# Kernel optimization log

Hardware: AMD Instinct MI355X
Metric: run time of the kernel (lower is better)

The kernel has to match this reference:

```python
import functools
import jax, jax.numpy as jnp
from jax import lax


D_MODEL = 1024
BATCH = 16
SEQ = 2048
DEPTH = 2

GRID_W = 64
CTX_LEN = 256
N_MIXERS = 2
N_MOD = 6
EPS = 1e-6
GLA_HEADS = 4
GLA_KEY_DIM = D_MODEL // 2
GLA_VAL_DIM = D_MODEL
GLA_HEAD_K = GLA_KEY_DIM // GLA_HEADS
GLA_HEAD_V = GLA_VAL_DIM // GLA_HEADS
GLA_GATE_RANK = 16
GLA_GATE_TAU = 16.0
GLA_CHUNK = 64
GLA_IN_DIM = 2 * GLA_KEY_DIM + 2 * GLA_VAL_DIM + 2 * GLA_GATE_RANK
SC_DIM = D_MODEL
CONV_WIDTH = 3
FFN_HIDDEN = 5 * D_MODEL // 2


def rmsnorm(x, gain):
    x32 = x.astype(jnp.float32)
    y = x32 * lax.rsqrt(jnp.mean(x32 * x32, axis=-1, keepdims=True) + EPS)
    return y.astype(x.dtype) * gain


def modulate(x, gain, shift, scale):
    return rmsnorm(x, gain) * (1 + scale) + shift


def dwconv3(u, w, axis):
    n = u.shape[axis]
    pad = [(0, 0)] * u.ndim
    pad[axis] = (1, 1)
    up = jnp.pad(u, pad)
    out = lax.slice_in_dim(up, 0, n, axis=axis) * w[0]
    for tap in range(1, CONV_WIDTH):
        out = out + lax.slice_in_dim(up, tap, tap + n, axis=axis) * w[tap]
    return out


def conv_grid(u, w, rows, axis):
    b, t, ch = u.shape
    return dwconv3(u.reshape(b, rows, GRID_W, ch), w, axis).reshape(b, t, ch)


def conv_seq(u, w):
    return dwconv3(u, w, 1)


def heads(t, dh):
    return t.reshape(t.shape[0], t.shape[1], -1, dh)


def gla_log_decay(a_low, w_a2, b_a):
    z = (a_low @ w_a2 + b_a).astype(jnp.float32)
    return heads(jax.nn.log_sigmoid(z) / GLA_GATE_TAU, GLA_HEAD_K)


def gla_scan(q, k, v, log_a, s0):
    bsz, t, nh, _ = q.shape
    dv = v.shape[-1]
    n = t // GLA_CHUNK

    def to_chunks(a):
        return a.astype(jnp.float32).reshape(bsz, n, GLA_CHUNK, nh, a.shape[-1]).transpose(1, 0, 3, 2, 4)

    xs = tuple(to_chunks(a) for a in (q, k, v, log_a))
    mask = jnp.tril(jnp.ones((GLA_CHUNK, GLA_CHUNK), dtype=bool))

    def step(s, inp):
        qi, ki, vi, gi = inp
        bcum = jnp.cumsum(gi, axis=-2)
        b_last = bcum[..., -1:, :]
        q_s = qi * jnp.exp(bcum)
        k_s = ki * jnp.exp(-bcum)
        k_d = ki * jnp.exp(b_last - bcum)
        att = jnp.where(mask, jnp.einsum('bhik,bhjk->bhij', q_s, k_s), 0.0)
        o = jnp.einsum('bhik,bhkv->bhiv', q_s, s) + jnp.einsum('bhij,bhjv->bhiv', att, vi)
        s_new = jnp.exp(b_last[..., 0, :])[..., None] * s + jnp.einsum('bhjk,bhjv->bhkv', k_d, vi)
        return s_new, o

    s_fin, oc = lax.scan(step, s0.astype(jnp.float32), xs)
    o = oc.transpose(1, 0, 3, 2, 4).reshape(bsz, t, nh, dv)
    return o, s_fin


def gla_state(k, v, log_a):
    bcum = jnp.cumsum(log_a, axis=1)
    k_d = k.astype(jnp.float32) * jnp.exp(bcum[:, -1:] - bcum)
    return jnp.einsum('bthk,bthv->bhkv', k_d, v.astype(jnp.float32))


def gla_split_cols(p):
    kt, vt, r = GLA_KEY_DIM, GLA_VAL_DIM, GLA_GATE_RANK
    return jnp.split(p, [kt, 2 * kt, 2 * kt + vt, 2 * kt + 2 * vt, 2 * kt + 2 * vt + r], axis=-1)


def gla_mixer(h, w_in, w_a2, b_a, head_gain, w_out, s0_f, s0_b):
    q, k, v, g, a_f, a_b = gla_split_cols(h @ w_in)
    q = heads(q, GLA_HEAD_K) * (GLA_HEAD_K ** -0.5)
    k = heads(k, GLA_HEAD_K)
    v = heads(v, GLA_HEAD_V)
    la_f = gla_log_decay(a_f, w_a2[0], b_a[0])
    la_b = gla_log_decay(a_b, w_a2[1], b_a[1])
    o_f, s_f = gla_scan(q, k, v, la_f, s0_f)
    flip = functools.partial(jnp.flip, axis=1)
    o_b, s_b = gla_scan(flip(q), flip(k), flip(v), flip(la_b), s0_b)
    o = o_f + flip(o_b)
    o = o * lax.rsqrt(jnp.mean(o * o, axis=-1, keepdims=True) + EPS)
    o = (o.astype(h.dtype) * head_gain).reshape(h.shape[0], h.shape[1], GLA_VAL_DIM)
    return (o * jax.nn.silu(g)) @ w_out, s_f, s_b


def gla_context_states(h, w_in, w_a2, b_a):
    kt, vt = GLA_KEY_DIM, GLA_VAL_DIM
    k, v = jnp.split(h @ w_in[:, kt:2 * kt + vt], [kt], axis=-1)
    a_f, a_b = jnp.split(h @ w_in[:, 2 * kt + 2 * vt:], 2, axis=-1)
    k = heads(k, GLA_HEAD_K)
    v = heads(v, GLA_HEAD_V)
    s_f = gla_state(k, v, gla_log_decay(a_f, w_a2[0], b_a[0]))
    s_b = gla_state(jnp.flip(k, 1), jnp.flip(v, 1), jnp.flip(gla_log_decay(a_b, w_a2[1], b_a[1]), 1))
    return s_f, s_b


def short_conv_mixer(h, w_in, conv_w, w_out, conv_fn):
    bg, cg, v = jnp.split(h @ w_in, 3, axis=-1)
    return (bg * conv_fn(cg * v, conv_w)) @ w_out


def conv_ffn(h, w_up, conv_w, conv_b, w_down, conv_fn):
    u = conv_fn(h @ w_up, conv_w) + conv_b
    a, gt = jnp.split(u, 2, axis=-1)
    return (a * jax.nn.silu(gt)) @ w_down


def setup_inputs(seed: int = 0) -> dict:
    key = jax.random.key(seed)
    ks = jax.random.split(key, 24)
    n_a = (DEPTH + N_MIXERS - 1) // N_MIXERS
    n_b = DEPTH // N_MIXERS
    f32 = jnp.float32

    def nrm(k, shape, scale):
        return jax.random.normal(k, shape, f32) * scale

    return {
        'x': nrm(ks[0], (BATCH, SEQ, D_MODEL), 1.0),
        'c': nrm(ks[1], (BATCH, D_MODEL), 1.0),
        'ctx': nrm(ks[2], (BATCH, CTX_LEN, D_MODEL), 1.0),
        'c_ctx': nrm(ks[3], (D_MODEL,), 1.0),
        'ada_w': nrm(ks[4], (DEPTH, D_MODEL, N_MOD * D_MODEL), 0.5 * D_MODEL ** -0.5),
        'ada_b': nrm(ks[5], (DEPTH, N_MOD * D_MODEL), 0.02),
        'norm_mix': 1.0 + nrm(ks[6], (DEPTH, D_MODEL), 0.02),
        'norm_ffn': 1.0 + nrm(ks[7], (DEPTH, D_MODEL), 0.02),
        'gla_w_in': nrm(ks[8], (n_a, D_MODEL, GLA_IN_DIM), D_MODEL ** -0.5),
        'gla_w_a2': nrm(ks[9], (n_a, 2, GLA_GATE_RANK, GLA_KEY_DIM), GLA_GATE_RANK ** -0.5),
        'gla_b_a': nrm(ks[10], (n_a, 2, GLA_KEY_DIM), 0.1),
        'gla_head_norm': 1.0 + nrm(ks[11], (n_a, GLA_HEAD_V), 0.02),
        'gla_w_out': nrm(ks[12], (n_a, GLA_VAL_DIM, D_MODEL), GLA_VAL_DIM ** -0.5),
        'sc_w_in': nrm(ks[13], (n_b, D_MODEL, 3 * SC_DIM), D_MODEL ** -0.5),
        'sc_conv_w': nrm(ks[14], (n_b, CONV_WIDTH, SC_DIM), CONV_WIDTH ** -0.5),
        'sc_w_out': nrm(ks[15], (n_b, SC_DIM, D_MODEL), SC_DIM ** -0.5),
        'ffn_w_up': nrm(ks[16], (DEPTH, D_MODEL, 2 * FFN_HIDDEN), D_MODEL ** -0.5),
        'ffn_conv_w': nrm(ks[17], (DEPTH, CONV_WIDTH, 2 * FFN_HIDDEN), CONV_WIDTH ** -0.5),
        'ffn_conv_b': nrm(ks[18], (DEPTH, 2 * FFN_HIDDEN), 0.02),
        'ffn_w_down': nrm(ks[19], (DEPTH, FFN_HIDDEN, D_MODEL), FFN_HIDDEN ** -0.5),
        'final_norm': 1.0 + nrm(ks[20], (D_MODEL,), 0.02),
    }


def reference(x, c, ctx, c_ctx, ada_w, ada_b, norm_mix, norm_ffn, gla_w_in, gla_w_a2, gla_b_a,
              gla_head_norm, gla_w_out, sc_w_in, sc_conv_w, sc_w_out, ffn_w_up, ffn_conv_w,
              ffn_conv_b, ffn_w_down, final_norm):
    rows = x.shape[1] // GRID_W
    conv_lat_rows = functools.partial(conv_grid, rows=rows, axis=2)
    conv_lat_cols = functools.partial(conv_grid, rows=rows, axis=1)
    h, hc = x, ctx
    sc, scc = jax.nn.silu(c), jax.nn.silu(c_ctx)
    for i in range(DEPTH):
        mixer, j = i % N_MIXERS, i // N_MIXERS
        ctx_later = any(l % N_MIXERS == 0 for l in range(i + 1, DEPTH))
        m = [t[:, None, :] for t in jnp.split(sc @ ada_w[i] + ada_b[i], N_MOD, axis=-1)]
        need_ctx = (mixer == 0) or ctx_later
        if need_ctx:
            mc = jnp.split(scc @ ada_w[i] + ada_b[i], N_MOD, axis=-1)
            hnc = modulate(hc, norm_mix[i], mc[0], mc[1])
        hn = modulate(h, norm_mix[i], m[0], m[1])
        if mixer == 0:
            if ctx_later:
                zero = jnp.zeros((hc.shape[0], GLA_HEADS, GLA_HEAD_K, GLA_HEAD_V), jnp.float32)
                yc, s_f, s_b = gla_mixer(hnc, gla_w_in[j], gla_w_a2[j], gla_b_a[j], gla_head_norm[j],
                                         gla_w_out[j], zero, zero)
            else:
                s_f, s_b = gla_context_states(hnc, gla_w_in[j], gla_w_a2[j], gla_b_a[j])
            y, _, _ = gla_mixer(hn, gla_w_in[j], gla_w_a2[j], gla_b_a[j], gla_head_norm[j],
                                gla_w_out[j], s_f, s_b)
        else:
            y = short_conv_mixer(hn, sc_w_in[j], sc_conv_w[j], sc_w_out[j], conv_lat_rows)
            if ctx_later:
                yc = short_conv_mixer(hnc, sc_w_in[j], sc_conv_w[j], sc_w_out[j], conv_seq)
        h = h + m[2] * y
        h = h + m[5] * conv_ffn(modulate(h, norm_ffn[i], m[3], m[4]), ffn_w_up[i], ffn_conv_w[i],
                                ffn_conv_b[i], ffn_w_down[i], conv_lat_cols)
        if ctx_later:
            hc = hc + mc[2] * yc
            hc = hc + mc[5] * conv_ffn(modulate(hc, norm_ffn[i], mc[3], mc[4]), ffn_w_up[i],
                                       ffn_conv_w[i], ffn_conv_b[i], ffn_w_down[i], conv_seq)
    return rmsnorm(h, final_norm)
```

## Files before the change

kernel.hip:

```cpp
#include <hip/hip_runtime.h>
#include <hip/hip_cooperative_groups.h>
#include <cstdio>
#include <cstdint>
namespace cg = cooperative_groups;
namespace pg8 {
#define PG8_LAS __attribute__((address_space(3)))
typedef unsigned short bf16_t;
typedef short bf16x8 __attribute__((ext_vector_type(8)));
typedef float f32x4 __attribute__((ext_vector_type(4)));
typedef unsigned u32x4 __attribute__((ext_vector_type(4)));
constexpr int BM = 256, BK = 64, HALF = 128, HTB = HALF * BK * 2  , STAGE_BYTES = 8 * HTB, NXCD = 8, WGM = 8;

__host__ __device__ __forceinline__ int lds_byte(int r, int c) { const int st = (r >> 4) * 2 + (c >> 5), rr = r & 15, cc = c & 31, ob = rr * 64 + cc * 2; return st * 1024 + (ob ^ (((ob >> 9) & 1) << 5)); }
__host__ __device__ __forceinline__ void stage_rc(int b, int& R, int& C) { const int st = b / 1024, sb = b % 1024, swz = sb ^ (((sb >> 9) & 1) << 5); R = (st >> 1) * 16 + swz / 64; C = (st & 1) * 32 + (swz % 64) / 2; }
__host__ __device__ __forceinline__ int perm32(int rho) { const int n = rho >> 4, i = rho & 15; return 8 * (i >> 2) + 4 * n + (i & 3); }

struct Unit { int pm, pn; };
struct Gemm { const bf16_t* A; const bf16_t* Bt; int M, N, K; };

struct StaticOrder {
    int nM, nN, nwg, G, c;
    __host__ __device__ void init(int M, int N, int G_, int c_) { nM = M / BM; nN = N / BM; nwg = nM * nN; G = G_; c = c_; }
    __host__ __device__ bool next(int i, Unit& u) const {
        const long L = (long)i * G + c; if (L >= nwg) return false;
        int wgid = (int)L; { const int q = nwg / NXCD, r = nwg % NXCD, xcd = wgid % NXCD, off = wgid / NXCD; wgid = (xcd < r ? xcd * (q + 1) : r * (q + 1) + (xcd - r) * q) + off; }
        const int nig = WGM * nN, gid = wgid / nig, fm = gid * WGM, gsz = (nM - fm) < WGM ? (nM - fm) : WGM;
        u.pm = fm + ((wgid % nig) % gsz); u.pn = (wgid % nig) / gsz; return true;
    }
    __device__ __forceinline__ void a_ready(const Unit&) const {}
    __device__ __forceinline__ void done(const Unit&) const {}
};


__device__ __forceinline__ unsigned cvt_pk_bf16(float lo, float hi) { unsigned r; asm volatile("v_cvt_pk_bf16_f32 %0, %1, %2" : "=v"(r) : "v"(lo), "v"(hi)); return r; }

struct EpiBf16 {
    static constexpr bool PERM = true, AFTER_DRAIN = false;
    bf16_t* O; int ldc;
    __device__ __forceinline__ void operator()(const f32x4 (&acc)[2][2][4][2], const Unit& u, int wr, int wc, int fr, int fq) const {
        const int row0 = u.pm * BM + wr * 64 + fr; const int col0 = u.pn * BM + wc * 32 + 8 * fq;
#pragma unroll
        for (int ai = 0; ai < 2; ++ai)
#pragma unroll
            for (int m = 0; m < 4; ++m) { bf16_t* rowp = O + (size_t)(row0 + ai * HALF + m * 16) * ldc + col0;
#pragma unroll
                for (int bj = 0; bj < 2; ++bj) { const f32x4 v0 = acc[ai][bj][m][0], v1 = acc[ai][bj][m][1];
                    u32x4 w; w.x = cvt_pk_bf16(v0[0], v0[1]); w.y = cvt_pk_bf16(v0[2], v0[3]); w.z = cvt_pk_bf16(v1[0], v1[1]); w.w = cvt_pk_bf16(v1[2], v1[3]);
                    *(u32x4*)(rowp + bj * HALF) = w; } }
    }
};
struct EpiProj {
    static constexpr bool PERM = true, AFTER_DRAIN = false;
    bf16_t* O; int ldc; float* alow; int pn_low;
    __device__ __forceinline__ void operator()(const f32x4 (&acc)[2][2][4][2], const Unit& u, int wr, int wc, int fr, int fq) const {
        const int row0 = u.pm * BM + wr * 64 + fr; const int col0 = u.pn * BM + wc * 32 + 8 * fq;
#pragma unroll
        for (int ai = 0; ai < 2; ++ai)
#pragma unroll
            for (int m = 0; m < 4; ++m) { bf16_t* rowp = O + (size_t)(row0 + ai * HALF + m * 16) * ldc + col0;
#pragma unroll
                for (int bj = 0; bj < 2; ++bj) { const f32x4 v0 = acc[ai][bj][m][0], v1 = acc[ai][bj][m][1];
                    u32x4 w; w.x = cvt_pk_bf16(v0[0], v0[1]); w.y = cvt_pk_bf16(v0[2], v0[3]); w.z = cvt_pk_bf16(v1[0], v1[1]); w.w = cvt_pk_bf16(v1[2], v1[3]);
                    *(u32x4*)(rowp + bj * HALF) = w; } }
        if (u.pn == pn_low && wc == 0) {
#pragma unroll
            for (int ai = 0; ai < 2; ++ai)
#pragma unroll
                for (int m = 0; m < 4; ++m) { float* ap = alow + (size_t)(row0 + ai * HALF + m * 16) * 32 + 8 * fq;
                    *(f32x4*)(ap) = acc[ai][0][m][0]; *(f32x4*)(ap + 4) = acc[ai][0][m][1]; }
        }
    }
};
struct EpiResid {
    static constexpr bool PERM = false, AFTER_DRAIN = false;
    const float* base; float* out; const float* gate; int gstride; int rows_per_b; int ldc;
    __device__ __forceinline__ void operator()(const f32x4 (&acc)[2][2][4][2], const Unit& u, int wr, int wc, int fr, int fq) const {
        const int row0 = u.pm * BM + wr * 64 + fr, col0 = u.pn * BM + wc * 32 + 4 * fq;
        const int b = (u.pm * BM) / rows_per_b;
        f32x4 gv[2][2];
#pragma unroll
        for (int bj = 0; bj < 2; ++bj)
#pragma unroll
            for (int n = 0; n < 2; ++n) gv[bj][n] = *(const f32x4*)(gate + (size_t)b * gstride + col0 + bj * HALF + n * 16);
#pragma unroll
        for (int ai = 0; ai < 2; ++ai)
#pragma unroll
            for (int m = 0; m < 4; ++m) { const size_t off = (size_t)(row0 + ai * HALF + m * 16) * ldc + col0;
#pragma unroll
                for (int bj = 0; bj < 2; ++bj)
#pragma unroll
                    for (int n = 0; n < 2; ++n) { const f32x4 bs = *(const f32x4*)(base + off + bj * HALF + n * 16);
                        *(f32x4*)(out + off + bj * HALF + n * 16) = bs + gv[bj][n] * acc[ai][bj][m][n]; } }
    }
};

template <class Epi, class Sched, bool ALIGN_EPI = false, bool SP2 = false>
__device__ __forceinline__ void gemm_phase(PG8_LAS unsigned char* lds, const Gemm g, const Sched& S, const Epi& E) {
    const int tid = threadIdx.x, wid = __builtin_amdgcn_readfirstlane(tid >> 6), lane = tid & 63, wr = wid >> 2, wc = wid & 3, fr = lane & 15, fq = lane >> 4;
    const int K = g.K, nt = K / BK;
    unsigned voffA[2], voffB[2];
#pragma unroll
    for (int i = 0; i < 2; ++i) { int R, C; stage_rc(tid * 16 + i * 8192, R, C); const int Rb = Epi::PERM ? ((R & ~31) + perm32(R & 31)) : R;
        voffA[i] = (unsigned)(R * K + C) * 2u; voffB[i] = (unsigned)(Rb * K + C) * 2u; }
    const size_t kstep = (size_t)(BK * 2);
    const size_t hstep = (size_t)HALF * K * 2;
    const size_t tstep = 2 * hstep;
    const unsigned ldsw = (unsigned)wid * 1024u;
    const int aoff = lds_byte(wr * 64 + fr, fq * 8), boff = lds_byte(wc * 32 + fr, fq * 8);
#define PG8_SA(b, h) (((b) * 2 + (h)) * HTB)
#define PG8_SB(b, h) ((4 + (b) * 2 + (h)) * HTB)
#define PG8_STAGE(bufoff, gbase, voff) do { _Pragma("unroll") for (int _i = 0; _i < 2; ++_i) \
        __builtin_amdgcn_global_load_lds((const unsigned*)((const char*)(gbase) + (voff)[_i]), (PG8_LAS unsigned*)(lds + (bufoff) + ldsw + _i * 8192), 16, 0, 0); } while (0)
#define PG8_LDA(dst, b, h) do { _Pragma("unroll") for (int m = 0; m < 4; ++m) _Pragma("unroll") for (int k = 0; k < 2; ++k) dst[m][k] = *(const PG8_LAS bf16x8*)(lds + PG8_SA(b, h) + aoff + m * 2048 + k * 1024); } while (0)
#define PG8_LDB(dst, b, h) do { _Pragma("unroll") for (int n = 0; n < 2; ++n) _Pragma("unroll") for (int k = 0; k < 2; ++k) dst[n][k] = *(const PG8_LAS bf16x8*)(lds + PG8_SB(b, h) + boff + n * 2048 + k * 1024); } while (0)
#define PG8_MMA(ai, bj, At, Bt) do { __builtin_amdgcn_s_setprio(1); _Pragma("unroll") for (int m = 0; m < 4; ++m) _Pragma("unroll") for (int n = 0; n < 2; ++n) _Pragma("unroll") for (int k = 0; k < 2; ++k) \
        acc[ai][bj][m][n] = __builtin_amdgcn_mfma_f32_16x16x32_bf16(Bt[n][k], At[m][k], acc[ai][bj][m][n], 0, 0, 0); __builtin_amdgcn_s_setprio(0); } while (0)
#define PG8_WAIT_V(n) asm volatile("s_waitcnt vmcnt(" #n ")" ::: "memory")
#define PG8_WAIT_L(n) asm volatile("s_waitcnt lgkmcnt(" #n ")" ::: "memory")
#define PG8_BAR __builtin_amdgcn_s_barrier()
#define PG8_SCHED __builtin_amdgcn_sched_barrier(0)
    Unit cur, nxt; int ui = 0;
    if (!S.next(0, cur)) return;
    f32x4 acc[2][2][4][2];
#pragma unroll
    for (int a = 0; a < 2; ++a)
#pragma unroll
        for (int b = 0; b < 2; ++b)
#pragma unroll
            for (int m = 0; m < 4; ++m)
#pragma unroll
                for (int n = 0; n < 2; ++n) acc[a][b][m][n] = (f32x4){0.f, 0.f, 0.f, 0.f};
    bf16x8 At[4][2], B0[2][2], B1[2][2];
    const char* cA = (const char*)g.A + (size_t)cur.pm * tstep; const char* cB = (const char*)g.Bt + (size_t)cur.pn * tstep;
    S.a_ready(cur);
    if constexpr (SP2) {
        PG8_STAGE(PG8_SB(0, 0), cB, voffB); PG8_STAGE(PG8_SB(0, 1), cB + hstep, voffB); PG8_STAGE(PG8_SA(0, 0), cA, voffA); PG8_STAGE(PG8_SA(0, 1), cA + hstep, voffA);
        if (wr == 1) PG8_BAR;
        PG8_WAIT_V(2); PG8_BAR;
        PG8_STAGE(PG8_SB(1, 0), cB + kstep, voffB); PG8_STAGE(PG8_SA(1, 0), cA + kstep, voffA); PG8_STAGE(PG8_SB(1, 1), cB + hstep + kstep, voffB);
        PG8_WAIT_V(6); PG8_BAR;
    } else {
        PG8_STAGE(PG8_SB(0, 0), cB, voffB); PG8_STAGE(PG8_SA(0, 0), cA, voffA); PG8_STAGE(PG8_SB(0, 1), cB + hstep, voffB); PG8_STAGE(PG8_SA(0, 1), cA + hstep, voffA);
        if (wr == 1) PG8_BAR;
        PG8_WAIT_V(4); PG8_BAR;
        PG8_STAGE(PG8_SB(1, 0), cB + kstep, voffB); PG8_STAGE(PG8_SA(1, 0), cA + kstep, voffA); PG8_STAGE(PG8_SB(1, 1), cB + hstep + kstep, voffB);
        PG8_WAIT_V(6); PG8_BAR;
    }
    for (;;) {
        const bool has_next = S.next(ui + 1, nxt);
        const char* nA = has_next ? (const char*)g.A + (size_t)nxt.pm * tstep : cA; const char* nB = has_next ? (const char*)g.Bt + (size_t)nxt.pn * tstep : cB;
        for (int t = 0; t < nt; t += 2) {
            const bool last = (t == nt - 2);
            const char* a1 = cA + (size_t)(t + 1) * kstep;
            const char* a2 = last ? nA : cA + (size_t)(t + 2) * kstep; const char* b2 = last ? nB : cB + (size_t)(t + 2) * kstep;
            const char* a3 = a2 + kstep; const char* b3 = b2 + kstep;
            if (last && has_next) S.a_ready(nxt);
            if constexpr (SP2) {
            PG8_LDB(B0, 0, 0); PG8_LDB(B1, 0, 1); PG8_SCHED; PG8_LDA(At, 0, 0); PG8_STAGE(PG8_SA(1, 1), a1 + hstep, voffA);
            PG8_WAIT_V(8); PG8_WAIT_L(0); PG8_BAR; PG8_MMA(0, 0, At, B0); PG8_MMA(0, 1, At, B1); PG8_BAR; PG8_SCHED;
            PG8_LDA(At, 0, 1); PG8_STAGE(PG8_SB(0, 0), b2, voffB); PG8_STAGE(PG8_SB(0, 1), b2 + hstep, voffB); PG8_STAGE(PG8_SA(0, 0), a2, voffA);
            PG8_WAIT_V(8); PG8_WAIT_L(0); PG8_BAR; PG8_MMA(1, 0, At, B0); PG8_MMA(1, 1, At, B1); PG8_BAR; PG8_SCHED;
            PG8_LDB(B0, 1, 0); PG8_LDB(B1, 1, 1); PG8_SCHED; PG8_LDA(At, 1, 0); PG8_STAGE(PG8_SA(0, 1), a2 + hstep, voffA);
            PG8_WAIT_V(8); PG8_WAIT_L(0); PG8_BAR; PG8_MMA(0, 0, At, B0); PG8_MMA(0, 1, At, B1); PG8_BAR; PG8_SCHED;
            PG8_LDA(At, 1, 1); PG8_STAGE(PG8_SB(1, 0), b3, voffB); PG8_STAGE(PG8_SB(1, 1), b3 + hstep, voffB); PG8_STAGE(PG8_SA(1, 0), a3, voffA);
            PG8_WAIT_V(8); PG8_WAIT_L(0); PG8_BAR; PG8_MMA(1, 0, At, B0); PG8_MMA(1, 1, At, B1); PG8_BAR; PG8_SCHED;
            } else {
            PG8_LDB(B0, 0, 0); PG8_SCHED; PG8_LDA(At, 0, 0); PG8_STAGE(PG8_SA(1, 1), a1 + hstep, voffA);
            PG8_WAIT_L(8); PG8_BAR; PG8_WAIT_L(0); PG8_MMA(0, 0, At, B0); PG8_BAR; PG8_SCHED;
            PG8_LDB(B1, 0, 1); PG8_STAGE(PG8_SB(0, 0), b2, voffB);
            PG8_BAR; PG8_WAIT_L(0); PG8_MMA(0, 1, At, B1); PG8_BAR;
            PG8_LDA(At, 0, 1); PG8_STAGE(PG8_SA(0, 0), a2, voffA);
            PG8_BAR; PG8_WAIT_L(0); PG8_MMA(1, 0, At, B0); PG8_BAR; PG8_SCHED;
            PG8_STAGE(PG8_SB(0, 1), b2 + hstep, voffB);
            PG8_WAIT_V(6); PG8_BAR; PG8_MMA(1, 1, At, B1); PG8_BAR;
            PG8_LDB(B0, 1, 0); PG8_SCHED; PG8_LDA(At, 1, 0); PG8_STAGE(PG8_SA(0, 1), a2 + hstep, voffA);
            PG8_WAIT_L(8); PG8_BAR; PG8_WAIT_L(0); PG8_MMA(0, 0, At, B0); PG8_BAR; PG8_SCHED;
            PG8_LDB(B1, 1, 1); PG8_STAGE(PG8_SB(1, 0), b3, voffB);
            PG8_BAR; PG8_WAIT_L(0); PG8_MMA(0, 1, At, B1); PG8_BAR;
// ... 64 lines not shown
constexpr size_t WS_U = 128 * MiB;
constexpr size_t WS_ACT = 288 * MiB;
constexpr size_t WS_BCV = 128 * MiB;
constexpr size_t WS_END = 490 * MiB;

__device__ __forceinline__ unsigned f2bf(float f) { unsigned u = __builtin_bit_cast(unsigned, f); return (u + 0x7fffu + ((u >> 16) & 1u)) >> 16; }
__device__ __forceinline__ unsigned pk2(float lo, float hi) { return f2bf(lo) | (f2bf(hi) << 16); }
__device__ __forceinline__ float bflo(unsigned w) { return __builtin_bit_cast(float, w << 16); }
__device__ __forceinline__ float bfhi(unsigned w) { return __builtin_bit_cast(float, w & 0xffff0000u); }
__device__ __forceinline__ float bf2f(bf16 h) { return __builtin_bit_cast(float, ((unsigned)h) << 16); }
__device__ __forceinline__ float silu_f(float v) { return v / (1.0f + __expf(-v)); }
__device__ __forceinline__ float wave_sum(float v) {
#pragma unroll
    for (int o = 1; o < 64; o <<= 1) v += __shfl_xor(v, o);
    return v;
}
__device__ __forceinline__ void unpack8(const v4u w, float (&f)[8]) { f[0] = bflo(w.x); f[1] = bfhi(w.x); f[2] = bflo(w.y); f[3] = bfhi(w.y); f[4] = bflo(w.z); f[5] = bfhi(w.z); f[6] = bflo(w.w); f[7] = bfhi(w.w); }
__device__ __forceinline__ v4u pack8(const float (&f)[8]) { v4u w; w.x = pk2(f[0], f[1]); w.y = pk2(f[2], f[3]); w.z = pk2(f[4], f[5]); w.w = pk2(f[6], f[7]); return w; }

struct Params { const float* in[N_IN]; float* out; unsigned char* ws; int ph_lo, ph_hi; };

__device__ __forceinline__ void transpose_item(const float* W, int K, int N, bf16* WT, int k0, int n0, int rowbase, LAS float* scr, int lane) {
#pragma unroll 8
    for (int i = 0; i < 32; ++i) { const int kk = 2 * i + (lane >> 5); scr[kk * 33 + (lane & 31)] = W[(size_t)(k0 + kk) * N + n0 + (lane & 31)]; }
    asm volatile("s_waitcnt lgkmcnt(0)" ::: "memory");
    const int c = lane & 7;
#pragma unroll
    for (int j = 0; j < 4; ++j) { const int n = (lane >> 3) + 8 * j; const LAS float* s = scr + (8 * c) * 33 + n;
        v4u o; o.x = pk2(s[0 * 33], s[1 * 33]); o.y = pk2(s[2 * 33], s[3 * 33]); o.z = pk2(s[4 * 33], s[5 * 33]); o.w = pk2(s[6 * 33], s[7 * 33]);
        *(v4u*)(WT + (size_t)(rowbase + n) * K + k0 + 8 * c) = o; }
    asm volatile("s_waitcnt lgkmcnt(0)" ::: "memory");
}
__device__ __forceinline__ int uprow(int n) { return n < FH ? ((n >> 7) * 256 + (n & 127)) : ((((n - FH) >> 7) * 256) + 128 + ((n - FH) & 127)); }

__device__ __forceinline__ void phase_prep(const Params& P, LAS unsigned char* lds, int tid, int wave, int lane) {
    const int G = gridDim.x, gw = blockIdx.x * NWAVES + wave, NGW = G * NWAVES;
    unsigned char* ws = P.ws;
    LAS float* scr = (LAS float*)(lds + wave * 16384);
    constexpr int I_WIN = (D / 64) * (GIN / 32), I_WOUT = (D / 64) * (D / 32), I_SCIN = (D / 64) * (3 * D / 32), I_UP = (D / 64) * (FUP / 32), I_DN = (FH / 64) * (D / 32);
    constexpr int NITEMS = I_WIN + 2 * I_WOUT + I_SCIN + 2 * I_UP + 2 * I_DN;
    for (int it = gw; it < NITEMS; it += NGW) {
        int r = it;
        if (r < I_WIN) { const int nb = GIN / 32, kb = r / nb, n0 = 32 * (r % nb); transpose_item(P.in[I_GWIN], D, GIN, (bf16*)(ws + WS_WIN), 64 * kb, n0, n0, scr, lane); continue; } r -= I_WIN;
        if (r < I_WOUT) { const int nb = D / 32, kb = r / nb, n0 = 32 * (r % nb); transpose_item(P.in[I_GWOUT], D, D, (bf16*)(ws + WS_WOUT), 64 * kb, n0, n0, scr, lane); continue; } r -= I_WOUT;
        if (r < I_WOUT) { const int nb = D / 32, kb = r / nb, n0 = 32 * (r % nb); transpose_item(P.in[I_SCWOUT], D, D, (bf16*)(ws + WS_SCOUT), 64 * kb, n0, n0, scr, lane); continue; } r -= I_WOUT;
        if (r < I_SCIN) { const int nb = 3 * D / 32, kb = r / nb, n0 = 32 * (r % nb); transpose_item(P.in[I_SCWIN], D, 3 * D, (bf16*)(ws + WS_SCIN), 64 * kb, n0, n0, scr, lane); continue; } r -= I_SCIN;
        if (r < 2 * I_UP) { const int l = r / I_UP; r -= l * I_UP; const int nb = FUP / 32, kb = r / nb, n0 = 32 * (r % nb);
            transpose_item(P.in[I_FUP] + (size_t)l * D * FUP, D, FUP, (bf16*)(ws + WS_WUP) + (size_t)l * FUP * D, 64 * kb, n0, uprow(n0), scr, lane); continue; } r -= 2 * I_UP;
        { const int l = r / I_DN; r -= l * I_DN; const int nb = D / 32, kb = r / nb, n0 = 32 * (r % nb);
            transpose_item(P.in[I_FDN] + (size_t)l * FH * D, FH, D, (bf16*)(ws + WS_WDN) + (size_t)l * D * FH, 64 * kb, n0, n0, scr, lane); }
    }
    { v4u* z = (v4u*)((bf16*)(ws + WS_WIN) + (size_t)GIN * D); const int n16 = (GINP - GIN) * D * 2 / 16;
      for (int i = blockIdx.x * NTHREADS + tid; i < n16; i += G * NTHREADS) z[i] = (v4u){0u, 0u, 0u, 0u}; }
    __syncthreads();
    if ((int)blockIdx.x < 192) {
        LAS float* s = (LAS float*)lds;
        LAS float* red = s + MODROWS * D;
        for (int i = tid; i < MODROWS * D; i += NTHREADS) { const int b = i >> 10, k = i & 1023; const float cv = b < 16 ? P.in[I_C][b * D + k] : P.in[I_CCTX][k]; s[i] = silu_f(cv); }
        __syncthreads();
        float* MOD = (float*)(ws + WS_MOD);
        for (int it = blockIdx.x; it < 192; it += G) {
            const int layer = it / 96, cb = it % 96, col = cb * 64 + lane;
            const float* W = P.in[I_ADAW] + (size_t)layer * D * NMOD;
            float acc[MODROWS];
#pragma unroll
            for (int b = 0; b < MODROWS; ++b) acc[b] = 0.f;
            for (int k = wave * 128; k < wave * 128 + 128; k += 4) {
                const float w0 = W[(size_t)(k + 0) * NMOD + col], w1 = W[(size_t)(k + 1) * NMOD + col], w2 = W[(size_t)(k + 2) * NMOD + col], w3 = W[(size_t)(k + 3) * NMOD + col];
#pragma unroll
                for (int b = 0; b < MODROWS; ++b) { const f32x4 sv = *(const LAS f32x4*)(s + b * D + k); acc[b] += sv[0] * w0 + sv[1] * w1 + sv[2] * w2 + sv[3] * w3; }
            }
#pragma unroll
            for (int b = 0; b < MODROWS; ++b) red[(wave * MODROWS + b) * 64 + lane] = acc[b];
            __syncthreads();
            for (int o = tid; o < MODROWS * 64; o += NTHREADS) { const int b = o >> 6, l = o & 63; float sum = 0.f;
#pragma unroll
                for (int w = 0; w < NWAVES; ++w) sum += red[(w * MODROWS + b) * 64 + l];
                MOD[(size_t)(layer * MODROWS + b) * NMOD + cb * 64 + l] = sum + P.in[I_ADAB][layer * NMOD + cb * 64 + l]; }
            __syncthreads();
        }
    }
}

__device__ __forceinline__ void modulate_rows(const float* src, int nrows, int rows_per_b, int bfix, const float* gain, const float* mod, int shift_i, int scale_i, bf16* dst, int gw, int NGW, int lane) {
    for (int row = gw; row < nrows; row += NGW) {
        const int b = bfix >= 0 ? bfix : row / rows_per_b;
        const f32x4* xr = (const f32x4*)(src + (size_t)row * D) + lane;
        f32x4 v[4]; float ss = 0.f;
#pragma unroll
        for (int j = 0; j < 4; ++j) { v[j] = xr[64 * j]; ss += (v[j][0] * v[j][0] + v[j][1] * v[j][1]) + (v[j][2] * v[j][2] + v[j][3] * v[j][3]); }
        const float rstd = 1.0f / sqrtf(wave_sum(ss) * (1.0f / D) + EPS);
        const float* sh = mod + (size_t)b * NMOD + shift_i * D; const float* sc = mod + (size_t)b * NMOD + scale_i * D;
        v2u* o8 = (v2u*)(dst + (size_t)row * D) + lane;
#pragma unroll
        for (int j = 0; j < 4; ++j) { const int idx = 4 * lane + 256 * j; const f32x4 g = *(const f32x4*)(gain + idx), s4 = *(const f32x4*)(sh + idx), c4 = *(const f32x4*)(sc + idx);
            const f32x4 y = ((v[j] * rstd) * g) * (c4 + 1.0f) + s4; v2u w; w.x = pk2(y[0], y[1]); w.y = pk2(y[2], y[3]); o8[64 * j] = w; }
    }
}
__device__ __forceinline__ void final_norm_rows(float* h, const float* gain, int gw, int NGW, int lane) {
    for (int row = gw; row < NTOK; row += NGW) {
        f32x4* xr = (f32x4*)(h + (size_t)row * D) + lane;
        f32x4 v[4]; float ss = 0.f;
#pragma unroll
        for (int j = 0; j < 4; ++j) { v[j] = xr[64 * j]; ss += (v[j][0] * v[j][0] + v[j][1] * v[j][1]) + (v[j][2] * v[j][2] + v[j][3] * v[j][3]); }
        const float rstd = 1.0f / sqrtf(wave_sum(ss) * (1.0f / D) + EPS);
#pragma unroll
        for (int j = 0; j < 4; ++j) { const f32x4 g = *(const f32x4*)(gain + 4 * lane + 256 * j); xr[64 * j] = (v[j] * rstd) * g; }
    }
}

__device__ __forceinline__ void phase_scan_naive(const Params& P, LAS unsigned char* lds, int tid) {
    const int half = tid >> 8, t8 = tid & 255;
    LAS float* buf = (LAS float*)lds + half * 768;
    const bf16* PROJ = (const bf16*)(P.ws + WS_PROJ); const float* ALOW = (const float*)(P.ws + WS_ALOW);
    for (int it0 = blockIdx.x * 2; it0 < BATCH * 4 * 2; it0 += gridDim.x * 2) {
        const int item = it0 + half, b = item >> 3, h = (item >> 1) & 3, dir = item & 1;
        bf16* O = (bf16*)(P.ws + (dir ? WS_OB : WS_OF));
        float S[HK];
#pragma unroll
        for (int c = 0; c < HK; ++c) S[c] = 0.f;
        float w2[RANK], ba = 0.f;
#pragma unroll
        for (int r = 0; r < RANK; ++r) w2[r] = 0.f;
        if (t8 < HK) {
#pragma unroll
            for (int r = 0; r < RANK; ++r) w2[r] = P.in[I_GWA2][(dir * RANK + r) * KD + h * HK + t8];
            ba = P.in[I_GBA][dir * KD + h * HK + t8]; }
        for (int step = 0; step < CTXL + SEQ; ++step) {
            const bool isctx = step < CTXL; const int idx = isctx ? step : step - CTXL, n = isctx ? CTXL : SEQ, pos = dir ? n - 1 - idx : idx;
            const size_t row = isctx ? (size_t)NTOK + b * CTXL + pos : (size_t)b * SEQ + pos;
            LAS float* cur = buf + (step & 1) * 384;
            const bf16* pr = PROJ + row * GINP;
            if (t8 < HK) {
                const float q = bf2f(pr[h * HK + t8]) * 0.08838834764831845f, k = bf2f(pr[KD + h * HK + t8]);
                const float* al = ALOW + row * 32 + dir * RANK; float z = ba;
#pragma unroll
                for (int r = 0; r < RANK; ++r) z += al[r] * w2[r];
                const float ls = fminf(z, 0.f) - log1pf(expf(-fabsf(z)));
                cur[t8] = q; cur[128 + t8] = k; cur[256 + t8] = expf(ls * (1.0f / 16.0f));
            }
            const float v = bf2f(pr[2 * KD + h * HV + t8]);
            __syncthreads();
            float o = 0.f;
#pragma unroll
            for (int c = 0; c < HK; c += 4) { const f32x4 q4 = *(const LAS f32x4*)(cur + c), k4 = *(const LAS f32x4*)(cur + 128 + c), a4 = *(const LAS f32x4*)(cur + 256 + c);
#pragma unroll
                for (int j = 0; j < 4; ++j) { S[c + j] = a4[j] * S[c + j] + k4[j] * v; o += q4[j] * S[c + j]; } }
            if (!isctx) O[row * VD + h * HV + t8] = (bf16)f2bf(o);
        }
    }
}

__device__ __forceinline__ void phase_gate(const Params& P, int gw, int NGW, int lane) {
    const bf16* OF = (const bf16*)(P.ws + WS_OF); const bf16* OB = (const bf16*)(P.ws + WS_OB); const bf16* PROJ = (const bf16*)(P.ws + WS_PROJ); bf16* A = (bf16*)(P.ws + WS_HN);
    const float* hg = P.in[I_GHN] + ((16 * lane) & 255);
    float hgv[16];
#pragma unroll
    for (int i = 0; i < 16; ++i) hgv[i] = hg[i];
    for (int row = gw; row < NTOK; row += NGW) {
        const v4u* pf = (const v4u*)(OF + (size_t)row * VD + 16 * lane); const v4u* pb = (const v4u*)(OB + (size_t)row * VD + 16 * lane); const v4u* pg = (const v4u*)(PROJ + (size_t)row * GINP + 2 * KD + VD + 16 * lane);
        float o[16], t[8], g[16];
        unpack8(pf[0], t);
#pragma unroll
        for (int i = 0; i < 8; ++i) o[i] = t[i];
        unpack8(pf[1], t);
#pragma unroll
        for (int i = 0; i < 8; ++i) o[8 + i] = t[i];
        unpack8(pb[0], t);
#pragma unroll
        for (int i = 0; i < 8; ++i) o[i] += t[i];
        unpack8(pb[1], t);
#pragma unroll
        for (int i = 0; i < 8; ++i) o[8 + i] += t[i];
        unpack8(pg[0], t);
#pragma unroll
        for (int i = 0; i < 8; ++i) g[i] = t[i];
// ... 220 lines not shown
#pragma unroll
                for (int i = 0; i < 16; ++i) { const float v = (ch ? o[1][i] : o[0][i]) + X[64 * i]; op[(size_t)((i & 3) + 8 * (i >> 2) + 4 * hh) * VD] = (bf16)f2bf(v); }
            }
            if (s + 1 < 36) SCN_STORE(BUF - bo);
            __syncthreads();
        }
#undef SCN_ROW0
#undef SCN_LOAD
#undef SCN_STORE
    }
}
#undef MFMA32
#undef MFMA16
}

#define XB_TMO      128
#define XB_XCNT(j)  (256  + 64 * (j))
#define XB_XSUB(j)  (1280 + 64 * (j))
#define XB_XGEN(j)  (2304 + 64 * (j))
#define XB_TOP      3328
#define XB_TOPGEN   3392
#define XCD_BAR_WORDS 3456
#define XB_SPIN_CAP (1u << 18)

__device__ __forceinline__ unsigned xb_ld(unsigned* p)              { return __hip_atomic_load(p, __ATOMIC_RELAXED, __HIP_MEMORY_SCOPE_AGENT); }
__device__ __forceinline__ unsigned xb_add(unsigned* p, unsigned v) { return __hip_atomic_fetch_add(p, v, __ATOMIC_RELAXED, __HIP_MEMORY_SCOPE_AGENT); }
__device__ __forceinline__ unsigned xb_xcc_id() { return (unsigned)__builtin_amdgcn_s_getreg((3 << 11) | 20) & 0xFu; }
#define XB_SPIN(cond, bar) do { unsigned _sp = 0; while (cond) { __builtin_amdgcn_s_sleep(1); \
    if ((++_sp & 255u) == 0u) { if (xb_ld(&(bar)[XB_TMO])) break; if (_sp > XB_SPIN_CAP) { atomicAdd(&(bar)[XB_TMO], 1u); break; } } } } while (0)

struct XcdBarrier {
    unsigned* bar; unsigned x;
    volatile LAS unsigned* st;
};

__device__ __forceinline__ XcdBarrier xcd_barrier_post(unsigned* bar, volatile LAS unsigned* st) {
    XcdBarrier b; b.bar = bar; b.x = xb_xcc_id(); b.st = st;
    if (threadIdx.x == 0) (void)xb_add(&bar[XB_XCNT(b.x)], 1u);
    return b;
}
__device__ __forceinline__ void xcd_barrier_complete(unsigned* bar, unsigned x, unsigned& nloc, unsigned& nx) {
    const unsigned G = gridDim.x * gridDim.y * gridDim.z;
    unsigned sum, cnt, mine, sp = 0u;
    for (;;) {
        sum = 0u; cnt = 0u; mine = 0u;
#pragma unroll
        for (unsigned j = 0; j < 16; ++j) { const unsigned c = xb_ld(&bar[XB_XCNT(j)]); sum += c; cnt += (c > 0u) ? 1u : 0u; mine = (j == x) ? c : mine; }
        if (sum == G) break;
        __builtin_amdgcn_s_sleep(1);
        if ((++sp & 255u) == 0u) { if (xb_ld(&bar[XB_TMO])) break; if (sp > XB_SPIN_CAP) { atomicAdd(&bar[XB_TMO], 1u); break; } }
    }
    nloc = mine > 0u ? mine : 1u; nx = cnt > 0u ? cnt : 1u;
}

__device__ __forceinline__ void xcd_barrier(const XcdBarrier& b) {
    asm volatile("s_waitcnt vmcnt(0)" ::: "memory");
    __syncthreads();
    if (threadIdx.x == 0) {
        unsigned* bar = b.bar;
        __builtin_amdgcn_s_waitcnt(0);
        unsigned nloc = b.st[0], nx = b.st[1];
        if (nloc == 0u) { xcd_barrier_complete(bar, b.x, nloc, nx); b.st[0] = nloc; b.st[1] = nx; }
        const unsigned old = xb_add(&bar[XB_XSUB(b.x)], 1u);
        const unsigned gen = old / nloc;
        if (old + 1u == (gen + 1u) * nloc) {
            __builtin_amdgcn_fence(__ATOMIC_RELEASE, "agent");
            asm volatile("s_waitcnt vmcnt(0)" ::: "memory");
            const unsigned og = xb_add(&bar[XB_TOP], 1u);
            const unsigned tg = og / nx;
            if (og + 1u == (tg + 1u) * nx) xb_add(&bar[XB_TOPGEN], 1u);
            else XB_SPIN(xb_ld(&bar[XB_TOPGEN]) == tg, bar);
            __builtin_amdgcn_fence(__ATOMIC_ACQUIRE, "agent");
            xb_add(&bar[XB_XGEN(b.x)], 1u);
            asm volatile("s_waitcnt vmcnt(0)" ::: "memory");
        } else {
            XB_SPIN(xb_ld(&bar[XB_XGEN(b.x)]) == gen, bar);
            __builtin_amdgcn_fence(__ATOMIC_ACQUIRE, "agent");
            asm volatile("s_waitcnt vmcnt(0)" ::: "memory");
        }
    }
    __syncthreads();
}

enum { PH_PREP = 0, PH_MOD0, PH_GIN, PH_SCAN, PH_GATE, PH_GOUT, PH_FFN0  , PH_MOD1 = PH_FFN0 + 6, PH_SCIN, PH_SCCONV, PH_SCOUT, PH_FFN1, PH_FINAL = PH_FFN1 + 6, N_PHASES };

#define IN(k) (lo <= (k) && (k) < hi)
#define SEAM(k) do { if (IN(k) && IN((k) + 1)) xcd_barrier(bar); } while (0)

__device__ __forceinline__ void ffn_block(const Params& P, LAS unsigned char* lds, const XcdBarrier& bar, int layer, int k0, int lo, int hi) {
    const int tid = threadIdx.x, lane = tid & 63, wave = __builtin_amdgcn_readfirstlane(tid >> 6);
    const int G = gridDim.x, gw = blockIdx.x * NWAVES + wave, NGW = G * NWAVES, gtid = blockIdx.x * NTHREADS + tid, NT = G * NTHREADS;
    unsigned char* ws = P.ws;
    const float* MODL = (const float*)(ws + WS_MOD) + (size_t)layer * MODROWS * NMOD;
    if (IN(k0)) modulate_rows(P.out, NTOK, SEQ, -1, P.in[I_NFFN] + layer * D, MODL, 3, 4, (bf16*)(ws + WS_HN), gw, NGW, lane);
    SEAM(k0);
#pragma unroll
    for (int half = 0; half < 2; ++half) {
        if (IN(k0 + 1 + 2 * half)) {
            pg8::Gemm g{(const bf16*)(ws + WS_HN), (const bf16*)(ws + WS_WUP) + (size_t)layer * FUP * D + (size_t)half * FH * D, NTOK, FH, D};
            pg8::StaticOrder S; S.init(g.M, g.N, G, (int)blockIdx.x);
            pg8::EpiBf16 E{(bf16*)(ws + WS_U), FH};
            pg8::gemm_phase<pg8::EpiBf16, pg8::StaticOrder, true, true>(lds, g, S, E);
        }
        SEAM(k0 + 1 + 2 * half);
        if (IN(k0 + 2 + 2 * half)) phase_convgate(P, layer, half, gtid, NT);
        SEAM(k0 + 2 + 2 * half);
    }
    if (IN(k0 + 5)) {
        pg8::Gemm g{(const bf16*)(ws + WS_ACT), (const bf16*)(ws + WS_WDN) + (size_t)layer * D * FH, NTOK, D, FH};
        pg8::StaticOrder S; S.init(g.M, g.N, G, (int)blockIdx.x);
        pg8::EpiResid E{P.out, P.out, MODL + 5 * D, NMOD, SEQ, D};
        pg8::gemm_phase<pg8::EpiResid, pg8::StaticOrder, true, true>(lds, g, S, E);
    }
    SEAM(k0 + 5);
}

__global__ void __launch_bounds__(NTHREADS, 2) fwd_kernel(Params P) {
    extern __shared__ __attribute__((aligned(16))) unsigned char lds_raw[];
    LAS unsigned char* lds = (LAS unsigned char*)lds_raw;
    const int tid = threadIdx.x, lane = tid & 63, wave = __builtin_amdgcn_readfirstlane(tid >> 6);
    const int G = gridDim.x, gw = blockIdx.x * NWAVES + wave, NGW = G * NWAVES, gtid = blockIdx.x * NTHREADS + tid, NT = G * NTHREADS;
    unsigned char* ws = P.ws;
    const int lo = P.ph_lo, hi = P.ph_hi;
    const float* MOD = (const float*)(ws + WS_MOD);
    bf16* HN = (bf16*)(ws + WS_HN);
    { volatile LAS unsigned* misc = (volatile LAS unsigned*)(lds + LDS_MISC); if (tid < 64) misc[tid] = 0u; }
    __syncthreads();
    const XcdBarrier bar = xcd_barrier_post((unsigned*)(ws + WS_CTL) + CW_BAR, (volatile LAS unsigned*)(lds + LDS_MISC) + 8);

    if (IN(PH_PREP)) phase_prep(P, lds, tid, wave, lane);
    SEAM(PH_PREP);
    if (IN(PH_MOD0)) {
        modulate_rows(P.in[I_X], NTOK, SEQ, -1, P.in[I_NMIX], MOD, 0, 1, HN, gw, NGW, lane);
        modulate_rows(P.in[I_CTX], NCTX, CTXL, 16, P.in[I_NMIX], MOD, 0, 1, HN + (size_t)NTOK * D, gw, NGW, lane);
    }
    SEAM(PH_MOD0);
    if (IN(PH_GIN)) {
        pg8::Gemm g{HN, (const bf16*)(ws + WS_WIN), MROWS, GINP, D};
        pg8::StaticOrder S; S.init(g.M, g.N, G, (int)blockIdx.x);
        pg8::EpiProj E{(bf16*)(ws + WS_PROJ), GINP, (float*)(ws + WS_ALOW), 12};
        pg8::gemm_phase<pg8::EpiProj, pg8::StaticOrder, true, true>(lds, g, S, E);
    }
    SEAM(PH_GIN);
    #ifdef SCAN_NAIVE
    if (IN(PH_SCAN)) phase_scan_naive(P, lds, tid);
#else
    if (IN(PH_SCAN)) scn::phase_scan(P, lds, tid, wave, lane);
#endif
    SEAM(PH_SCAN);
    if (IN(PH_GATE)) phase_gate(P, gw, NGW, lane);
    SEAM(PH_GATE);
    if (IN(PH_GOUT)) {
        pg8::Gemm g{HN, (const bf16*)(ws + WS_WOUT), NTOK, D, D};
        pg8::StaticOrder S; S.init(g.M, g.N, G, (int)blockIdx.x);
        pg8::EpiResid E{P.in[I_X], P.out, MOD + 2 * D, NMOD, SEQ, D};
        pg8::gemm_phase<pg8::EpiResid, pg8::StaticOrder, true, true>(lds, g, S, E);
    }
    SEAM(PH_GOUT);
    ffn_block(P, lds, bar, 0, PH_FFN0, lo, hi);
    if (IN(PH_MOD1)) modulate_rows(P.out, NTOK, SEQ, -1, P.in[I_NMIX] + D, MOD + (size_t)MODROWS * NMOD, 0, 1, HN, gw, NGW, lane);
    SEAM(PH_MOD1);
    if (IN(PH_SCIN)) {
        pg8::Gemm g{HN, (const bf16*)(ws + WS_SCIN), NTOK, 3 * D, D};
        pg8::StaticOrder S; S.init(g.M, g.N, G, (int)blockIdx.x);
        pg8::EpiBf16 E{(bf16*)(ws + WS_BCV), 3 * D};
        pg8::gemm_phase<pg8::EpiBf16, pg8::StaticOrder, true, true>(lds, g, S, E);
    }
    SEAM(PH_SCIN);
    if (IN(PH_SCCONV)) phase_scconv(P, gtid, NT);
    SEAM(PH_SCCONV);
    if (IN(PH_SCOUT)) {
        pg8::Gemm g{HN, (const bf16*)(ws + WS_SCOUT), NTOK, D, D};
        pg8::StaticOrder S; S.init(g.M, g.N, G, (int)blockIdx.x);
        pg8::EpiResid E{P.out, P.out, MOD + (size_t)MODROWS * NMOD + 2 * D, NMOD, SEQ, D};
        pg8::gemm_phase<pg8::EpiResid, pg8::StaticOrder, true, true>(lds, g, S, E);
    }
    SEAM(PH_SCOUT);
    ffn_block(P, lds, bar, 1, PH_FFN1, lo, hi);
    if (IN(PH_FINAL)) final_norm_rows(P.out, P.in[I_FINAL], gw, NGW, lane);
}
#undef IN
#undef SEAM

#ifndef MK_ONE_LAUNCH
#define MK_ONE_LAUNCH 1
#endif
extern "C" void kernel_launch(void* const* d_in, const int* in_sizes, int n_in, void* d_out, int out_size, void* d_ws, size_t ws_size, hipStream_t stream) {
    static int grid = 0;
    if (grid == 0) {
        if (n_in != N_IN || out_size != NTOK * D || ws_size < WS_END) { fprintf(stderr, "kernel_launch: unexpected shapes (n_in %d out %d ws %zu)\n", n_in, out_size, ws_size); grid = -1; return; }
        int dev = 0, cus = 0, per_cu = 0;
        if (hipGetDevice(&dev) != hipSuccess || hipDeviceGetAttribute(&cus, hipDeviceAttributeMultiprocessorCount, dev) != hipSuccess) { grid = -1; return; }
        if (hipFuncSetAttribute((const void*)fwd_kernel, hipFuncAttributeMaxDynamicSharedMemorySize, LDS_BYTES) != hipSuccess) { fprintf(stderr, "kernel_launch: hipFuncSetAttribute failed\n"); grid = -1; return; }
        if (hipOccupancyMaxActiveBlocksPerMultiprocessor(&per_cu, (const void*)fwd_kernel, NTHREADS, LDS_BYTES) != hipSuccess || per_cu < 1) { fprintf(stderr, "kernel_launch: occupancy query says %d\n", per_cu); per_cu = 1; }
        (void)hipGetLastError();
        grid = cus;
    }
    if (grid < 0) return;
    (void)hipMemsetAsync((char*)d_ws + WS_CTL, 0, CTL_ZERO_BYTES, stream);
    Params p{};
    for (int i = 0; i < N_IN; ++i) p.in[i] = (const float*)d_in[i];
    p.out = (float*)d_out; p.ws = (unsigned char*)d_ws;
#if MK_ONE_LAUNCH
    p.ph_lo = 0; p.ph_hi = N_PHASES;
    void* args[] = {&p};
    hipError_t e = hipLaunchCooperativeKernel((const void*)fwd_kernel, dim3(grid), dim3(NTHREADS), args, LDS_BYTES, stream);
    if (e != hipSuccess) fprintf(stderr, "cooperative launch failed: %s (grid %d)\n", hipGetErrorString(e), grid);
#else
    for (int ph = 0; ph < N_PHASES; ++ph) { p.ph_lo = ph; p.ph_hi = ph + 1; hipLaunchKernelGGL(fwd_kernel, dim3(grid), dim3(NTHREADS), LDS_BYTES, stream, p); }
#endif
}
```

Before: 3.073 ms.

## Fuse FFN depthwise conv and gating into up-projection GEMM epilogue

The FFN up-projection now runs as one GEMM over the full hidden width. Its epilogue applies the 3-tap column convolution, bias and SiLU gating in registers, using DPP lane shifts to fetch neighbouring rows, and writes the activation directly. To keep each conv neighbourhood inside one tile, the modulated FFN input rows are written in a permuted order. This removes two GEMM phases, two standalone convgate passes, the intermediate U buffer round trip, and several grid barriers. In exchange the epilogue has higher register pressure and relies on the intricate permutation being correct.

```diff
diff --git a/kernel.hip b/kernel.hip
--- a/kernel.hip
+++ b/kernel.hip
@@ -94,6 +94,42 @@
     }
 };
 
+
+__device__ __forceinline__ float dpp_shr4(float v) { return __builtin_bit_cast(float, __builtin_amdgcn_update_dpp(0, __builtin_bit_cast(int, v), 0x114, 0xF, 0xF, true)); }
+__device__ __forceinline__ float dpp_shl4(float v) { return __builtin_bit_cast(float, __builtin_amdgcn_update_dpp(0, __builtin_bit_cast(int, v), 0x104, 0xF, 0xF, true)); }
+__device__ __forceinline__ unsigned cvtpk2(float lo, float hi) { typedef float f2 __attribute__((ext_vector_type(2))); typedef __bf16 b2 __attribute__((ext_vector_type(2))); const f2 v = {lo, hi}; return __builtin_bit_cast(unsigned, __builtin_convertvector(v, b2)); }
+struct EpiConvGate {
+    static constexpr bool PERM = true, AFTER_DRAIN = false;
+    bf16_t* ACT; int ldact; const float* cw; const float* cb; int nup;
+    __device__ __forceinline__ void operator()(const f32x4 (&acc)[2][2][4][2], const Unit& u, int wr, int wc, int fr, int fq) const {
+        const int b = u.pm >> 3, u8 = u.pm & 7, hid = nup >> 1;
+        const int ch0 = u.pn * 128 + wc * 32 + 8 * fq;
+        bf16_t* obase = ACT + ((size_t)b * 2048 + (size_t)(8 * (fr >> 2)) * 64 + 8 * u8 + 4 * wr + (fr & 3)) * ldact + ch0;
+        unsigned pk[8][2];
+#pragma unroll
+        for (int n = 0; n < 2; ++n) {
+            const int ch = ch0 + 4 * n;
+            const f32x4 wa0 = *(const f32x4*)(cw + ch), wa1 = *(const f32x4*)(cw + nup + ch), wa2 = *(const f32x4*)(cw + 2 * nup + ch), ba = *(const f32x4*)(cb + ch);
+            const f32x4 wg0 = *(const f32x4*)(cw + hid + ch), wg1 = *(const f32x4*)(cw + nup + hid + ch), wg2 = *(const f32x4*)(cw + 2 * nup + hid + ch), bg = *(const f32x4*)(cb + hid + ch);
+            f32x4 ap0, an7, gp0, gn7;
+#pragma unroll
+            for (int e = 0; e < 4; ++e) { ap0[e] = dpp_shr4(acc[1][0][3][n][e]); an7[e] = dpp_shl4(acc[0][0][0][n][e]); gp0[e] = dpp_shr4(acc[1][1][3][n][e]); gn7[e] = dpp_shl4(acc[0][1][0][n][e]); }
+#pragma unroll
+            for (int e3 = 0; e3 < 8; ++e3) {
+                const f32x4 ua = acc[e3 >> 2][0][e3 & 3][n], ug = acc[e3 >> 2][1][e3 & 3][n];
+                const f32x4 ap = e3 ? acc[(e3 - 1 + 8) % 8 >> 2][0][(e3 - 1 + 8) % 8 & 3][n] : ap0, an = e3 < 7 ? acc[(e3 + 1) % 8 >> 2][0][(e3 + 1) % 8 & 3][n] : an7;
+                const f32x4 gp = e3 ? acc[(e3 - 1 + 8) % 8 >> 2][1][(e3 - 1 + 8) % 8 & 3][n] : gp0, gn = e3 < 7 ? acc[(e3 + 1) % 8 >> 2][1][(e3 + 1) % 8 & 3][n] : gn7;
+                const f32x4 A = ap * wa0 + ua * wa1 + an * wa2 + ba;
+                const f32x4 G = gp * wg0 + ug * wg1 + gn * wg2 + bg;
+                f32x4 r;
+#pragma unroll
+                for (int e = 0; e < 4; ++e) r[e] = A[e] * G[e] * __builtin_amdgcn_rcpf(1.0f + __expf(-G[e]));
+                if (n == 0) { pk[e3][0] = cvtpk2(r[0], r[1]); pk[e3][1] = cvtpk2(r[2], r[3]); }
+                else { u32x4 w; w.x = pk[e3][0]; w.y = pk[e3][1]; w.z = cvtpk2(r[0], r[1]); w.w = cvtpk2(r[2], r[3]); *(u32x4*)(obase + (size_t)(e3 * 64) * ldact) = w; }
+            }
+        }
+    }
+};
 template <class Epi, class Sched, bool ALIGN_EPI = false, bool SP2 = false>
 __device__ __forceinline__ void gemm_phase(PG8_LAS unsigned char* lds, const Gemm g, const Sched& S, const Epi& E) {
     const int tid = threadIdx.x, wid = __builtin_amdgcn_readfirstlane(tid >> 6), lane = tid & 63, wr = wid >> 2, wc = wid & 3, fr = lane & 15, fq = lane >> 4;
@@ -324,6 +360,8 @@
     }
 }
 
+__device__ __forceinline__ int ffn_perm_pos(int t) { const int b = t >> 11, r = (t >> 6) & 31, c = t & 63; return (b * 8 + (c >> 3)) * 256 + 128 * ((r >> 2) & 1) + 64 * ((c & 7) >> 2) + 16 * (r & 3) + 4 * (r >> 3) + (c & 3); }
+template <bool PERMROWS>
 __device__ __forceinline__ void modulate_rows(const float* src, int nrows, int rows_per_b, int bfix, const float* gain, const float* mod, int shift_i, int scale_i, bf16* dst, int gw, int NGW, int lane) {
     for (int row = gw; row < nrows; row += NGW) {
         const int b = bfix >= 0 ? bfix : row / rows_per_b;
@@ -333,7 +371,7 @@
         for (int j = 0; j < 4; ++j) { v[j] = xr[64 * j]; ss += (v[j][0] * v[j][0] + v[j][1] * v[j][1]) + (v[j][2] * v[j][2] + v[j][3] * v[j][3]); }
         const float rstd = 1.0f / sqrtf(wave_sum(ss) * (1.0f / D) + EPS);
         const float* sh = mod + (size_t)b * NMOD + shift_i * D; const float* sc = mod + (size_t)b * NMOD + scale_i * D;
-        v2u* o8 = (v2u*)(dst + (size_t)row * D) + lane;
+        v2u* o8 = (v2u*)(dst + (size_t)(PERMROWS ? ffn_perm_pos(row) : row) * D) + lane;
 #pragma unroll
         for (int j = 0; j < 4; ++j) { const int idx = 4 * lane + 256 * j; const f32x4 g = *(const f32x4*)(gain + idx), s4 = *(const f32x4*)(sh + idx), c4 = *(const f32x4*)(sc + idx);
             const f32x4 y = ((v[j] * rstd) * g) * (c4 + 1.0f) + s4; v2u w; w.x = pk2(y[0], y[1]); w.y = pk2(y[2], y[3]); o8[64 * j] = w; }
@@ -720,37 +758,32 @@
     __syncthreads();
 }
 
-enum { PH_PREP = 0, PH_MOD0, PH_GIN, PH_SCAN, PH_GATE, PH_GOUT, PH_FFN0  , PH_MOD1 = PH_FFN0 + 6, PH_SCIN, PH_SCCONV, PH_SCOUT, PH_FFN1, PH_FINAL = PH_FFN1 + 6, N_PHASES };
+enum { PH_PREP = 0, PH_MOD0, PH_GIN, PH_SCAN, PH_GATE, PH_GOUT, PH_FFN0  , PH_MOD1 = PH_FFN0 + 3, PH_SCIN, PH_SCCONV, PH_SCOUT, PH_FFN1, PH_FINAL = PH_FFN1 + 3, N_PHASES };
 
 #define IN(k) (lo <= (k) && (k) < hi)
 #define SEAM(k) do { if (IN(k) && IN((k) + 1)) xcd_barrier(bar); } while (0)
 
 __device__ __forceinline__ void ffn_block(const Params& P, LAS unsigned char* lds, const XcdBarrier& bar, int layer, int k0, int lo, int hi) {
     const int tid = threadIdx.x, lane = tid & 63, wave = __builtin_amdgcn_readfirstlane(tid >> 6);
-    const int G = gridDim.x, gw = blockIdx.x * NWAVES + wave, NGW = G * NWAVES, gtid = blockIdx.x * NTHREADS + tid, NT = G * NTHREADS;
+    const int G = gridDim.x, gw = blockIdx.x * NWAVES + wave, NGW = G * NWAVES;
     unsigned char* ws = P.ws;
     const float* MODL = (const float*)(ws + WS_MOD) + (size_t)layer * MODROWS * NMOD;
-    if (IN(k0)) modulate_rows(P.out, NTOK, SEQ, -1, P.in[I_NFFN] + layer * D, MODL, 3, 4, (bf16*)(ws + WS_HN), gw, NGW, lane);
+    if (IN(k0)) modulate_rows<true>(P.out, NTOK, SEQ, -1, P.in[I_NFFN] + layer * D, MODL, 3, 4, (bf16*)(ws + WS_HN), gw, NGW, lane);
     SEAM(k0);
-#pragma unroll
-    for (int half = 0; half < 2; ++half) {
-        if (IN(k0 + 1 + 2 * half)) {
-            pg8::Gemm g{(const bf16*)(ws + WS_HN), (const bf16*)(ws + WS_WUP) + (size_t)layer * FUP * D + (size_t)half * FH * D, NTOK, FH, D};
-            pg8::StaticOrder S; S.init(g.M, g.N, G, (int)blockIdx.x);
-            pg8::EpiBf16 E{(bf16*)(ws + WS_U), FH};
-            pg8::gemm_phase<pg8::EpiBf16, pg8::StaticOrder, true, true>(lds, g, S, E);
-        }
-        SEAM(k0 + 1 + 2 * half);
-        if (IN(k0 + 2 + 2 * half)) phase_convgate(P, layer, half, gtid, NT);
-        SEAM(k0 + 2 + 2 * half);
-    }
-    if (IN(k0 + 5)) {
+    if (IN(k0 + 1)) {
+        pg8::Gemm g{(const bf16*)(ws + WS_HN), (const bf16*)(ws + WS_WUP) + (size_t)layer * FUP * D, NTOK, FUP, D};
+        pg8::StaticOrder S; S.init(g.M, g.N, G, (int)blockIdx.x);
+        pg8::EpiConvGate E{(bf16*)(ws + WS_ACT), FH, P.in[I_FCW] + (size_t)layer * 3 * FUP, P.in[I_FCB] + (size_t)layer * FUP, FUP};
+        pg8::gemm_phase<pg8::EpiConvGate, pg8::StaticOrder, true, true>(lds, g, S, E);
+    }
+    SEAM(k0 + 1);
+    if (IN(k0 + 2)) {
         pg8::Gemm g{(const bf16*)(ws + WS_ACT), (const bf16*)(ws + WS_WDN) + (size_t)layer * D * FH, NTOK, D, FH};
         pg8::StaticOrder S; S.init(g.M, g.N, G, (int)blockIdx.x);
         pg8::EpiResid E{P.out, P.out, MODL + 5 * D, NMOD, SEQ, D};
         pg8::gemm_phase<pg8::EpiResid, pg8::StaticOrder, true, true>(lds, g, S, E);
     }
-    SEAM(k0 + 5);
+    SEAM(k0 + 2);
 }
 
 __global__ void __launch_bounds__(NTHREADS, 2) fwd_kernel(Params P) {
@@ -769,8 +802,8 @@
     if (IN(PH_PREP)) phase_prep(P, lds, tid, wave, lane);
     SEAM(PH_PREP);
     if (IN(PH_MOD0)) {
-        modulate_rows(P.in[I_X], NTOK, SEQ, -1, P.in[I_NMIX], MOD, 0, 1, HN, gw, NGW, lane);
-        modulate_rows(P.in[I_CTX], NCTX, CTXL, 16, P.in[I_NMIX], MOD, 0, 1, HN + (size_t)NTOK * D, gw, NGW, lane);
+        modulate_rows<false>(P.in[I_X], NTOK, SEQ, -1, P.in[I_NMIX], MOD, 0, 1, HN, gw, NGW, lane);
+        modulate_rows<false>(P.in[I_CTX], NCTX, CTXL, 16, P.in[I_NMIX], MOD, 0, 1, HN + (size_t)NTOK * D, gw, NGW, lane);
     }
     SEAM(PH_MOD0);
     if (IN(PH_GIN)) {
@@ -796,7 +829,7 @@
     }
     SEAM(PH_GOUT);
     ffn_block(P, lds, bar, 0, PH_FFN0, lo, hi);
-    if (IN(PH_MOD1)) modulate_rows(P.out, NTOK, SEQ, -1, P.in[I_NMIX] + D, MOD + (size_t)MODROWS * NMOD, 0, 1, HN, gw, NGW, lane);
+    if (IN(PH_MOD1)) modulate_rows<false>(P.out, NTOK, SEQ, -1, P.in[I_NMIX] + D, MOD + (size_t)MODROWS * NMOD, 0, 1, HN, gw, NGW, lane);
     SEAM(PH_MOD1);
     if (IN(PH_SCIN)) {
         pg8::Gemm g{HN, (const bf16*)(ws + WS_SCIN), NTOK, 3 * D, D};
```

After: 2.553 ms. -16.9%, faster.
